# Kernel tuning notes

Hardware: AMD Instinct MI355X
Metric: run time of the kernel (lower is better)

## Reference

```python
import jax, jax.numpy as jnp
from jax import lax
import numpy as np

D_MODEL = 1024
BATCH = 2
SEQ = 8192
DEPTH = 1

D_MIX = D_MODEL
ROPE_THETA = 500000.0
Q_BLOCK = 128
NSA_HEADS = 8
NSA_KV_GROUPS = 2
NSA_HPG = NSA_HEADS // NSA_KV_GROUPS
NSA_HEAD_DIM = 64
NSA_ROPE_DIM = NSA_HEAD_DIM // 4
CMP_BLOCK = 32
CMP_STRIDE = 16
CMP_HIDDEN = 4 * NSA_HEAD_DIM
SLC_BLOCK = 64
SLC_TOPK = 16
WINDOW = 512
FORCE_SCORE = 1e9
MLA_HEADS = 8
MLA_NOPE_DIM = 64
MLA_ROPE_DIM = 32
MLA_V_DIM = 64
MLA_Q_RANK = 384
MLA_KV_RANK = 256
D_FF = 2816
ALPHA = (2.0 * DEPTH) ** 0.25
BETA = (8.0 * DEPTH) ** -0.25
N_MOD = 9
EPS = 1e-5

NSA_Q = NSA_HEADS * NSA_HEAD_DIM
NSA_KV = NSA_KV_GROUPS * NSA_HEAD_DIM
NSA_GATE = 3 * NSA_HEADS
IN_SIZES = [NSA_Q] + [NSA_KV] * 6 + [NSA_GATE, MLA_Q_RANK, MLA_KV_RANK, MLA_ROPE_DIM]
D_IN = sum(IN_SIZES)


def layer_norm(x, g, b):
    xf = x.astype(jnp.float32)
    mu = jnp.mean(xf, -1, keepdims=True)
    var = jnp.mean(jnp.square(xf - mu), -1, keepdims=True)
    return ((xf - mu) * lax.rsqrt(var + EPS) * g + b).astype(x.dtype)


def rms_norm(x, g):
    xf = x.astype(jnp.float32)
    return (xf * lax.rsqrt(jnp.mean(xf * xf, -1, keepdims=True) + EPS) * g).astype(x.dtype)


def rope(x, pos, dim):
    half = dim // 2
    inv = ROPE_THETA ** (-jnp.arange(half, dtype=jnp.float32) / half)
    ang = pos.astype(jnp.float32)[:, None] * inv[None, :]
    cos = jnp.cos(ang).astype(x.dtype)
    sin = jnp.sin(ang).astype(x.dtype)
    x1, x2, rest = x[..., :half], x[..., half:dim], x[..., dim:]
    return jnp.concatenate([x1 * cos - x2 * sin, x2 * cos + x1 * sin, rest], axis=-1)


def masked_softmax(s, mask):
    s = jnp.where(mask, s.astype(jnp.float32), -jnp.inf)
    m = jnp.max(s, -1, keepdims=True)
    m = jnp.where(jnp.isfinite(m), m, 0.0)
    e = jnp.where(mask, jnp.exp(s - m), 0.0)
    return e / jnp.maximum(jnp.sum(e, -1, keepdims=True), 1e-30)


def swiglu(u, wg, wu, wd):
    return (jax.nn.silu(u @ wg) * (u @ wu)) @ wd


def compress(kv, pos_emb, w1, w2):
    T = kv.shape[2]
    n_cmp = (T - CMP_BLOCK) // CMP_STRIDE + 1
    idx = np.arange(n_cmp)[:, None] * CMP_STRIDE + np.arange(CMP_BLOCK)[None, :]
    blocks = kv[:, :, idx] + pos_emb
    flat = blocks.reshape(blocks.shape[:3] + (CMP_BLOCK * NSA_HEAD_DIM,))
    return jax.nn.gelu(flat @ w1) @ w2


def gather_blocks(blocks, idx):
    return jax.vmap(jax.vmap(lambda kb, ix: kb[ix]))(blocks, idx)


def nsa_mixer(q, kc, vc, ks, vs, kw, vw, gate_logits, pos,
              cmp_k_pos, cmp_k_w1, cmp_k_w2, cmp_v_pos, cmp_v_w1, cmp_v_w2):
    B, T, _ = q.shape
    nb = T // Q_BLOCK
    scale = NSA_HEAD_DIM ** -0.5
    q = q.reshape(B, T, NSA_KV_GROUPS, NSA_HPG, NSA_HEAD_DIM).transpose(0, 2, 3, 1, 4)
    q = rope(q, pos, NSA_ROPE_DIM)
    gates = jax.nn.sigmoid(gate_logits.reshape(B, T, NSA_KV_GROUPS, NSA_HPG, 3).transpose(0, 2, 3, 1, 4))

    def kv_heads(a):
        return a.reshape(B, T, NSA_KV_GROUPS, NSA_HEAD_DIM).transpose(0, 2, 1, 3)

    kc, vc, ks, vs, kw, vw = [kv_heads(a) for a in (kc, vc, ks, vs, kw, vw)]
    kc, ks, kw = rope(kc, pos, NSA_ROPE_DIM), rope(ks, pos, NSA_ROPE_DIM), rope(kw, pos, NSA_ROPE_DIM)

    k_cmp = compress(kc, cmp_k_pos, cmp_k_w1, cmp_k_w2)
    v_cmp = compress(vc, cmp_v_pos, cmp_v_w1, cmp_v_w2)
    n_cmp = k_cmp.shape[2]
    cmp_start = np.arange(n_cmp) * CMP_STRIDE
    cmp_end = jnp.asarray(cmp_start + CMP_BLOCK - 1)
    n_slc = T // SLC_BLOCK
    n_sel = min(SLC_TOPK, n_slc)
    slc_start = np.arange(n_slc) * SLC_BLOCK
    overlap = jnp.asarray(((cmp_start[:, None] < slc_start[None, :] + SLC_BLOCK) &
                           (cmp_start[:, None] + CMP_BLOCK > slc_start[None, :])).astype(np.float32))
    ks_blk = ks.reshape(B, NSA_KV_GROUPS, n_slc, SLC_BLOCK, NSA_HEAD_DIM)
    vs_blk = vs.reshape(B, NSA_KV_GROUPS, n_slc, SLC_BLOCK, NSA_HEAD_DIM)
    pad = ((0, 0), (0, 0), (WINDOW, 0), (0, 0))
    kw_pad, vw_pad = jnp.pad(kw, pad), jnp.pad(vw, pad)
    jj = jnp.arange(n_slc)

    def block(args):
        i, qb, gb = args
        t = i * Q_BLOCK + jnp.arange(Q_BLOCK)
        s = jnp.einsum('bghqd,bgnd->bghqn', qb, k_cmp) * scale
        p_cmp = masked_softmax(s, cmp_end[None, :] <= t[:, None])
        o_cmp = jnp.einsum('bghqn,bgnd->bghqd', p_cmp.astype(v_cmp.dtype), v_cmp)
        imp = jnp.einsum('bghqn,nj->bgqj', p_cmp, overlap)
        cur = t // SLC_BLOCK
        causal_blk = (jj[None, :] * SLC_BLOCK) <= t[:, None]
        forced = (jj[None, :] == 0) | (jj[None, :] == cur[:, None]) | (jj[None, :] == cur[:, None] - 1)
        imp = jnp.where(forced & causal_blk, FORCE_SCORE, jnp.where(causal_blk, imp, -1.0))
        _, sel = lax.top_k(imp, n_sel)
        k_sel = gather_blocks(ks_blk, sel).reshape(B, NSA_KV_GROUPS, Q_BLOCK, n_sel * SLC_BLOCK, NSA_HEAD_DIM)
        v_sel = gather_blocks(vs_blk, sel).reshape(B, NSA_KV_GROUPS, Q_BLOCK, n_sel * SLC_BLOCK, NSA_HEAD_DIM)
        sel_pos = (sel[..., None] * SLC_BLOCK + jnp.arange(SLC_BLOCK)).reshape(B, NSA_KV_GROUPS, Q_BLOCK, n_sel * SLC_BLOCK)
        m_sel = (sel_pos <= t[None, None, :, None])[:, :, None]
        s = jnp.einsum('bghqd,bgqkd->bghqk', qb, k_sel) * scale
        p_sel = masked_softmax(s, m_sel)
        o_sel = jnp.einsum('bghqk,bgqkd->bghqd', p_sel.astype(v_sel.dtype), v_sel)
        kwb = lax.dynamic_slice_in_dim(kw_pad, i * Q_BLOCK, WINDOW + Q_BLOCK, axis=2)
        vwb = lax.dynamic_slice_in_dim(vw_pad, i * Q_BLOCK, WINDOW + Q_BLOCK, axis=2)
        s_pos = i * Q_BLOCK - WINDOW + jnp.arange(WINDOW + Q_BLOCK)
        diff = t[:, None] - s_pos[None, :]
        m_win = (s_pos[None, :] >= 0) & (diff >= 0) & (diff < WINDOW)
        s = jnp.einsum('bghqd,bgkd->bghqk', qb, kwb) * scale
        p_win = masked_softmax(s, m_win)
        o_win = jnp.einsum('bghqk,bgkd->bghqd', p_win.astype(vwb.dtype), vwb)
        gb = gb.astype(qb.dtype)
        return gb[..., 0:1] * o_cmp + gb[..., 1:2] * o_sel + gb[..., 2:3] * o_win

    qbs = jnp.moveaxis(q.reshape(B, NSA_KV_GROUPS, NSA_HPG, nb, Q_BLOCK, NSA_HEAD_DIM), 3, 0)
    gbs = jnp.moveaxis(gates.reshape(B, NSA_KV_GROUPS, NSA_HPG, nb, Q_BLOCK, 3), 3, 0)
    out = lax.map(block, (jnp.arange(nb), qbs, gbs))
    out = jnp.moveaxis(out, 0, 3).reshape(B, NSA_KV_GROUPS, NSA_HPG, T, NSA_HEAD_DIM)
    return out.transpose(0, 3, 1, 2, 4).reshape(B, T, NSA_HEADS * NSA_HEAD_DIM)


def mla_mixer(cq, ckv, k_rope, pos, q_norm_g, kv_norm_g, w_uq, w_ukv):
    B, T, _ = cq.shape
    nb = T // Q_BLOCK
    scale = (MLA_NOPE_DIM + MLA_ROPE_DIM) ** -0.5
    q = (rms_norm(cq, q_norm_g) @ w_uq).reshape(B, T, MLA_HEADS, MLA_NOPE_DIM + MLA_ROPE_DIM).transpose(0, 2, 1, 3)
    q_nope, q_rope = q[..., :MLA_NOPE_DIM], rope(q[..., MLA_NOPE_DIM:], pos, MLA_ROPE_DIM)
    kv = (rms_norm(ckv, kv_norm_g) @ w_ukv).reshape(B, T, MLA_HEADS, MLA_NOPE_DIM + MLA_V_DIM).transpose(0, 2, 1, 3)
    k_nope, v = kv[..., :MLA_NOPE_DIM], kv[..., MLA_NOPE_DIM:]
    k_rope = rope(k_rope, pos, MLA_ROPE_DIM)
    key_pos = jnp.arange(T)

    def block(args):
        i, qn, qr = args
        t = i * Q_BLOCK + jnp.arange(Q_BLOCK)
        s = (jnp.einsum('bhqd,bhkd->bhqk', qn, k_nope) + jnp.einsum('bhqd,bkd->bhqk', qr, k_rope)) * scale
        p = masked_softmax(s, key_pos[None, :] <= t[:, None])
        return jnp.einsum('bhqk,bhkd->bhqd', p.astype(v.dtype), v)

    qn_b = jnp.moveaxis(q_nope.reshape(B, MLA_HEADS, nb, Q_BLOCK, MLA_NOPE_DIM), 2, 0)
    qr_b = jnp.moveaxis(q_rope.reshape(B, MLA_HEADS, nb, Q_BLOCK, MLA_ROPE_DIM), 2, 0)
    out = lax.map(block, (jnp.arange(nb), qn_b, qr_b))
    out = jnp.moveaxis(out, 0, 2).reshape(B, MLA_HEADS, T, MLA_V_DIM)
    return out.transpose(0, 2, 1, 3).reshape(B, T, MLA_HEADS * MLA_V_DIM)


def setup_inputs(seed: int = 0) -> dict:
    key = jax.random.key(seed)
    ks = jax.random.split(key, 24)
    n = lambda k, shape, s: jax.random.normal(k, shape, jnp.float32) * s
    L = DEPTH
    return {
        "x": n(ks[0], (BATCH, SEQ, D_MODEL), 1.0),
        "c": n(ks[1], (BATCH, D_MODEL), 1.0),
        "w_ada": n(ks[2], (L, D_MODEL, N_MOD * D_MODEL), 0.25 * D_MODEL ** -0.5),
        "b_ada": n(ks[3], (L, N_MOD * D_MODEL), 0.01),
        "ln_g": 1.0 + n(ks[4], (L, 3, D_MODEL), 0.02),
        "ln_b": n(ks[5], (L, 3, D_MODEL), 0.02),
        "ffn1_wg": n(ks[6], (L, D_MODEL, D_FF), D_MODEL ** -0.5),
        "ffn1_wu": n(ks[7], (L, D_MODEL, D_FF), D_MODEL ** -0.5),
        "ffn1_wd": n(ks[8], (L, D_FF, D_MODEL), BETA * D_FF ** -0.5),
        "w_in": n(ks[9], (L, D_MODEL, D_IN), D_MODEL ** -0.5),
        "cmp_k_pos": n(ks[10], (L, CMP_BLOCK, NSA_HEAD_DIM), 0.02),
        "cmp_k_w1": n(ks[11], (L, CMP_BLOCK * NSA_HEAD_DIM, CMP_HIDDEN), (CMP_BLOCK * NSA_HEAD_DIM) ** -0.5),
        "cmp_k_w2": n(ks[12], (L, CMP_HIDDEN, NSA_HEAD_DIM), CMP_HIDDEN ** -0.5),
        "cmp_v_pos": n(ks[13], (L, CMP_BLOCK, NSA_HEAD_DIM), 0.02),
        "cmp_v_w1": n(ks[14], (L, CMP_BLOCK * NSA_HEAD_DIM, CMP_HIDDEN), (CMP_BLOCK * NSA_HEAD_DIM) ** -0.5),
        "cmp_v_w2": n(ks[15], (L, CMP_HIDDEN, NSA_HEAD_DIM), CMP_HIDDEN ** -0.5),
        "mla_q_norm": 1.0 + n(ks[16], (L, MLA_Q_RANK), 0.02),
        "mla_kv_norm": 1.0 + n(ks[17], (L, MLA_KV_RANK), 0.02),
        "mla_w_uq": n(ks[18], (L, MLA_Q_RANK, MLA_HEADS * (MLA_NOPE_DIM + MLA_ROPE_DIM)), MLA_Q_RANK ** -0.5),
        "mla_w_ukv": n(ks[19], (L, MLA_KV_RANK, MLA_HEADS * (MLA_NOPE_DIM + MLA_V_DIM)), MLA_KV_RANK ** -0.5),
        "w_out": n(ks[20], (L, D_MIX, D_MODEL), BETA * D_MIX ** -0.5),
# ... rest of the reference not shown
```

## Files before the change

kernel.hip:

```cpp
#include <hip/hip_runtime.h>
#include <hip/hip_cooperative_groups.h>
#include <cstdio>
#include <cstdint>
#include <cmath>
namespace cg = cooperative_groups;
namespace pg8 {
#define PG8_LAS __attribute__((address_space(3)))
typedef unsigned short bf16_t;
typedef short bf16x8 __attribute__((ext_vector_type(8)));
typedef float f32x4 __attribute__((ext_vector_type(4)));
typedef unsigned u32x4 __attribute__((ext_vector_type(4)));
constexpr int BM = 256, BK = 64, HALF = 128, HTB = HALF * BK * 2  , STAGE_BYTES = 8 * HTB, NXCD = 8, WGM = 8;

__host__ __device__ __forceinline__ int lds_byte(int r, int c) { const int st = (r >> 4) * 2 + (c >> 5), rr = r & 15, cc = c & 31, ob = rr * 64 + cc * 2; return st * 1024 + (ob ^ (((ob >> 9) & 1) << 5)); }
__host__ __device__ __forceinline__ void stage_rc(int b, int& R, int& C) { const int st = b / 1024, sb = b % 1024, swz = sb ^ (((sb >> 9) & 1) << 5); R = (st >> 1) * 16 + swz / 64; C = (st & 1) * 32 + (swz % 64) / 2; }
__host__ __device__ __forceinline__ int perm32(int rho) { const int n = rho >> 4, i = rho & 15; return 8 * (i >> 2) + 4 * n + (i & 3); }

struct Unit { int pm, pn; };
struct Gemm { const bf16_t* A; const bf16_t* Bt; int M, N, K; };

struct StaticOrder {
    int nM, nN, nwg, G, c;
    __host__ __device__ void init(int M, int N, int G_, int c_) { nM = M / BM; nN = N / BM; nwg = nM * nN; G = G_; c = c_; }
    __host__ __device__ bool next(int i, Unit& u) const {
// ... 152 lines not shown
#undef PG8_SA
#undef PG8_SB
#undef PG8_STAGE
#undef PG8_LDA
#undef PG8_LDB
#undef PG8_MMA
#undef PG8_WAIT_V
#undef PG8_WAIT_L
#undef PG8_BAR
#undef PG8_SCHED
}
}

#define LAS __attribute__((address_space(3)))
typedef unsigned short bf16;
typedef unsigned v4u __attribute__((ext_vector_type(4)));
typedef unsigned v2u __attribute__((ext_vector_type(2)));
typedef float f32x4 __attribute__((ext_vector_type(4)));
typedef short bf16x8 __attribute__((ext_vector_type(8)));
typedef short s16x4 __attribute__((ext_vector_type(4)));
#define LDS_WAIT() asm volatile("s_waitcnt lgkmcnt(0)" ::: "memory")

constexpr int BATCH = 2, T = 8192, D = 1024, M = BATCH * T, FF = 2816, DIN = 1976, DINP = 2048, NMOD = 9 * D;
constexpr float ALPHA = 1.18920711500272f;
constexpr float LN_EPS = 1e-5f;
constexpr float QS_NSA = 0.125f * 1.4426950408889634f;
constexpr float QS_MLA = 0.10206207261596575f * 1.4426950408889634f;
constexpr int LDS_BYTES = 147456;
constexpr int NTHREADS = 512;

constexpr size_t MiB = 1u << 20;
constexpr size_t WS_CTL = 832 * 1024, CTL_BYTES = 16 * 1024;
constexpr size_t WS_MOD = 0, WS_POSB = 128 * 1024, WS_CS8 = 256 * 1024, WS_CS16 = 57 * MiB;
constexpr size_t WS_WGU1 = 1 * MiB, WS_WD1 = 12 * MiB, WS_WGU2 = 18 * MiB, WS_WD2 = 29 * MiB, WS_WIN = 35 * MiB, WS_WOUT = 39 * MiB, WS_WUQ = 41 * MiB, WS_WUKV = 42 * MiB,
                 WS_W1K = 43 * MiB, WS_W1V = 44 * MiB, WS_KCMP = 45 * MiB, WS_VCMP = 45 * MiB + 512 * 1024, WS_YK = 46 * MiB, WS_YV = 50 * MiB, WS_GATES = 54 * MiB, WS_KR = 56 * MiB,
                 WS_U = 58 * MiB, WS_BIG = 90 * MiB;
constexpr size_t WS_HFF = WS_BIG, WS_H = WS_BIG, WS_QMLA = WS_BIG, WS_KVMLA = WS_BIG + 24 * MiB, WS_QN = WS_BIG + 64 * MiB, WS_KV6 = WS_BIG + 80 * MiB, WS_CQN = WS_BIG + 104 * MiB, WS_CKVN = WS_BIG + 116 * MiB;
constexpr size_t KV6_SEG = (size_t)BATCH * 2 * T * 64;
constexpr size_t WS_END = WS_BIG + 124 * MiB;
static_assert(WS_END <= 256 * MiB, "ws map");

struct Args { const float* in[24]; float* out; unsigned char* ws; double inv8[8]; double inv16[16]; };

__device__ __forceinline__ float wave_sum(float v) {
#pragma unroll
    for (int o = 1; o < 64; o <<= 1) v += __shfl_xor(v, o);
    return v;
}
__device__ __forceinline__ unsigned f2bf(float f) { unsigned u = __builtin_bit_cast(unsigned, f); return (u + 0x7fffu + ((u >> 16) & 1u)) >> 16; }
__device__ __forceinline__ unsigned pk2(float lo, float hi) { return f2bf(lo) | (f2bf(hi) << 16); }
__device__ __forceinline__ float bf2f(unsigned short h) { return __builtin_bit_cast(float, (unsigned)h << 16); }
__device__ __forceinline__ void rope_cs(int pos, double invrev, float& c, float& s) {
    double a = (double)pos * invrev; a -= __builtin_floor(a); const float f = (float)a;
    s = __builtin_amdgcn_sinf(f); c = __builtin_amdgcn_cosf(f);
}

namespace pg8 {
struct EpiSwiglu {
    static constexpr bool PERM = true, AFTER_DRAIN = false;
    bf16_t* O; int ldc;
    __device__ __forceinline__ void operator()(const f32x4 (&acc)[2][2][4][2], const Unit& u, int wr, int wc, int fr, int fq) const {
        const int row0 = u.pm * BM + wr * 64 + fr, col0 = u.pn * 128 + wc * 32 + 8 * fq;
#pragma unroll
        for (int ai = 0; ai < 2; ++ai)
#pragma unroll
            for (int m = 0; m < 4; ++m) {
                bf16_t* rowp = O + (size_t)(row0 + ai * HALF + m * 16) * ldc + col0;
                float h[8];
#pragma unroll
                for (int n = 0; n < 2; ++n)
#pragma unroll
                    for (int e = 0; e < 4; ++e) { const float g = acc[ai][0][m][n][e], up = acc[ai][1][m][n][e]; h[4 * n + e] = g * __builtin_amdgcn_rcpf(1.f + __expf(-g)) * up; }
                u32x4 w; w.x = cvt_pk_bf16(h[0], h[1]); w.y = cvt_pk_bf16(h[2], h[3]); w.z = cvt_pk_bf16(h[4], h[5]); w.w = cvt_pk_bf16(h[6], h[7]);
                *(u32x4*)rowp = w;
            }
    }
};
struct EpiResid {
    static constexpr bool PERM = false, AFTER_DRAIN = false;
    const float* xin; float* out; const float* gate; float coef;
    __device__ __forceinline__ void operator()(const f32x4 (&acc)[2][2][4][2], const Unit& u, int wr, int wc, int fr, int fq) const {
        const int row0 = u.pm * BM + wr * 64 + fr, col0 = u.pn * BM + wc * 32 + 4 * fq;
#pragma unroll
        for (int ai = 0; ai < 2; ++ai)
#pragma unroll
            for (int m = 0; m < 4; ++m) {
                const int row = row0 + ai * HALF + m * 16; const int b = row >> 13;
#pragma unroll
                for (int bj = 0; bj < 2; ++bj)
#pragma unroll
                    for (int n = 0; n < 2; ++n) {
                        const int col = col0 + bj * HALF + n * 16;
                        const f32x4 gv = *(const f32x4*)(gate + (size_t)b * 9216 + col);
                        const f32x4 xv = *(const f32x4*)(xin + (size_t)row * 1024 + col);
                        const f32x4 o = xv * ALPHA + (gv + 1.0f) * coef * acc[ai][bj][m][n];
                        *(f32x4*)(out + (size_t)row * 1024 + col) = o;
                    }
            }
    }
};
struct EpiF32 {
    static constexpr bool PERM = false, AFTER_DRAIN = false;
    float* out; int ldc;
    __device__ __forceinline__ void operator()(const f32x4 (&acc)[2][2][4][2], const Unit& u, int wr, int wc, int fr, int fq) const {
        const int row0 = u.pm * BM + wr * 64 + fr, col0 = u.pn * BM + wc * 32 + 4 * fq;
#pragma unroll
        for (int ai = 0; ai < 2; ++ai)
#pragma unroll
            for (int m = 0; m < 4; ++m)
#pragma unroll
                for (int bj = 0; bj < 2; ++bj)
#pragma unroll
                    for (int n = 0; n < 2; ++n) *(f32x4*)(out + (size_t)(row0 + ai * HALF + m * 16) * ldc + col0 + bj * HALF + n * 16) = acc[ai][bj][m][n];
    }
};
struct EpiQmla {
    static constexpr bool PERM = false, AFTER_DRAIN = false;
    bf16_t* O; const float* cst;
    __device__ __forceinline__ void operator()(const f32x4 (&acc)[2][2][4][2], const Unit& u, int wr, int wc, int fr, int fq) const {
        const int row0 = u.pm * BM + wr * 64 + fr, col0 = u.pn * BM + wc * 32 + 4 * fq;
        if (u.pn < 2) {
#pragma unroll
            for (int ai = 0; ai < 2; ++ai)
#pragma unroll
                for (int m = 0; m < 4; ++m)
#pragma unroll
                    for (int bj = 0; bj < 2; ++bj)
#pragma unroll
                        for (int n = 0; n < 2; ++n) { const f32x4 v = acc[ai][bj][m][n] * QS_MLA; unsigned lo = cvt_pk_bf16(v[0], v[1]), hi = cvt_pk_bf16(v[2], v[3]);
                            unsigned long long w = (unsigned long long)lo | ((unsigned long long)hi << 32);
                            *(unsigned long long*)(O + (size_t)(row0 + ai * HALF + m * 16) * 768 + col0 + bj * HALF + n * 16) = w; }
        } else {
#pragma unroll
            for (int ai = 0; ai < 2; ++ai)
#pragma unroll
                for (int m = 0; m < 4; ++m) {
                    const int row = row0 + ai * HALF + m * 16; const int pos = row & 8191;
                    const f32x4 cs = *(const f32x4*)(cst + (size_t)pos * 32 + 4 * fq), sn = *(const f32x4*)(cst + (size_t)pos * 32 + 16 + 4 * fq);
#pragma unroll
                    for (int bj = 0; bj < 2; ++bj) {
                        const f32x4 x1 = acc[ai][bj][m][0], x2 = acc[ai][bj][m][1];
                        const f32x4 o1 = (x1 * cs - x2 * sn) * QS_MLA, o2 = (x2 * cs + x1 * sn) * QS_MLA;
                        bf16_t* p = O + (size_t)row * 768 + col0 + bj * HALF;
                        *(unsigned long long*)(p) = (unsigned long long)cvt_pk_bf16(o1[0], o1[1]) | ((unsigned long long)cvt_pk_bf16(o1[2], o1[3]) << 32);
                        *(unsigned long long*)(p + 16) = (unsigned long long)cvt_pk_bf16(o2[0], o2[1]) | ((unsigned long long)cvt_pk_bf16(o2[2], o2[3]) << 32);
                    }
                }
        }
    }
};
}

namespace att {
constexpr int OFF_K = 0, OFF_V = 13312, OFF_SEL = 22528, OFF_IMP = 23552, OFF_OC = OFF_IMP + 64 * 132 * 4, OFF_END = OFF_OC + 8 * 512 * 16;
static_assert(OFF_END <= 147456 && OFF_OC % 16 == 0, "attention LDS map");
constexpr int VSTR = 72, ISTR = 132;
enum { CAUSAL = 0, WINDOW = 1, CMP = 2, SEL = 3 };
constexpr float NEG = -1e30f;

template <int DQK> struct Stage { v4u k0, k1, v; };

template <int DQK> __device__ __forceinline__ void stage_load(Stage<DQK>& s, const bf16* K0, int p0, const bf16* K1, int p1, const bf16* V, int pv, int tile, bool withV, int tid) {
    { const int key = tid >> 3, c = tid & 7; s.k0 = *(const v4u*)(K0 + (size_t)(64 * tile + key) * p0 + 8 * c); }
    if (DQK == 96) { if (tid < 256) { const int key = tid >> 2, c = tid & 3; s.k1 = *(const v4u*)(K1 + (size_t)(64 * tile + key) * p1 + 8 * c); } }
    if (withV) { const int w = tid >> 6, ky = tid & 63; s.v = *(const v4u*)(V + (size_t)(64 * tile + ky) * pv + 8 * w); }
}
template <int DQK> __device__ __forceinline__ void stage_store(const Stage<DQK>& s, LAS unsigned char* lds, bool withV, int tid) {
    constexpr int KSTR = DQK + 8;
    { const int key = tid >> 3, c = tid & 7; *(LAS v4u*)(lds + OFF_K + (key * KSTR + 8 * c) * 2) = s.k0; }
    if (DQK == 96) { if (tid < 256) { const int key = tid >> 2, c = tid & 3; *(LAS v4u*)(lds + OFF_K + (key * KSTR + 64 + 8 * c) * 2) = s.k1; } }
    if (withV) { const int w = tid >> 6, ky = tid & 63; LAS unsigned short* vt = (LAS unsigned short*)(lds + OFF_V);
#pragma unroll
        for (int e = 0; e < 8; ++e) vt[(8 * w + e) * VSTR + ky] = (unsigned short)((s.v[e >> 1] >> (16 * (e & 1))) & 0xffffu); }
}

template <int DQK> __device__ __forceinline__ void qk_tile(LAS unsigned char* lds, const bf16x8 (&qf)[DQK / 32], f32x4 (&s)[4], int fr, int fq) {
    constexpr int KSTR = DQK + 8, NKS = DQK / 32;
#pragma unroll
    for (int ss = 0; ss < 4; ++ss) {
        s[ss] = (f32x4){0.f, 0.f, 0.f, 0.f};
#pragma unroll
        for (int ks = 0; ks < NKS; ++ks) {
            const bf16x8 kf = *(const LAS bf16x8*)(lds + OFF_K + ((16 * ss + fr) * KSTR + 32 * ks + 8 * fq) * 2);
            s[ss] = __builtin_amdgcn_mfma_f32_16x16x32_bf16(kf, qf[ks], s[ss], 0, 0, 0);
        }
    }
}
template <int MODE> __device__ __forceinline__ bool key_ok(int kpos, int tpos, bool rowsel) {
    if (MODE == CAUSAL) return kpos <= tpos;
    if (MODE == WINDOW) return kpos <= tpos && kpos + 512 > tpos;
    if (MODE == CMP) return 16 * kpos + 31 <= tpos;
    return rowsel && kpos <= tpos;
}
template <int DQK, int MODE> __device__ __forceinline__ void qt_tile(LAS unsigned char* lds, const bf16x8 (&qf)[DQK / 32], int kbase, int tpos, bool rowsel, float& m, float& l, f32x4 (&o)[4], int fr, int fq) {
    f32x4 s[4];
    __builtin_amdgcn_sched_barrier(0);
    qk_tile<DQK>(lds, qf, s, fr, fq);
    __builtin_amdgcn_sched_barrier(0);
    float mx = NEG;
#pragma unroll
    for (int ss = 0; ss < 4; ++ss)
#pragma unroll
        for (int i = 0; i < 4; ++i) { const bool ok = key_ok<MODE>(kbase + 16 * ss + 4 * fq + i, tpos, rowsel); const float v = ok ? s[ss][i] : NEG; s[ss][i] = v; mx = fmaxf(mx, v); }
    mx = fmaxf(mx, __shfl_xor(mx, 16)); mx = fmaxf(mx, __shfl_xor(mx, 32));
    const float mnew = fmaxf(m, mx);
    const float alpha = __builtin_amdgcn_exp2f(m - mnew);
    float rs = 0.f;
#pragma unroll
    for (int ss = 0; ss < 4; ++ss)
#pragma unroll
        for (int i = 0; i < 4; ++i) { const float v = s[ss][i]; const float p = (v > -1e29f) ? __builtin_amdgcn_exp2f(v - mnew) : 0.f; s[ss][i] = p; rs += p; }
    l = l * alpha + rs; m = mnew;
#pragma unroll
    for (int dt = 0; dt < 4; ++dt) o[dt] = o[dt] * alpha;
    bf16x8 pb[2];
#pragma unroll
    for (int j = 0; j < 2; ++j) {
        const unsigned a0 = pk2(s[2 * j][0], s[2 * j][1]), a1 = pk2(s[2 * j][2], s[2 * j][3]), a2 = pk2(s[2 * j + 1][0], s[2 * j + 1][1]), a3 = pk2(s[2 * j + 1][2], s[2 * j + 1][3]);
        const v4u w = (v4u){a0, a1, a2, a3}; pb[j] = __builtin_bit_cast(bf16x8, w);
    }
    __builtin_amdgcn_sched_barrier(0);
#pragma unroll
    for (int dt = 0; dt < 4; ++dt)
#pragma unroll
        for (int j = 0; j < 2; ++j) {
            const LAS unsigned char* vp = lds + OFF_V + ((16 * dt + fr) * VSTR + 32 * j + 4 * fq) * 2;
            const v2u lo = *(const LAS v2u*)vp, hi = *(const LAS v2u*)(vp + 32);
            const v4u w = (v4u){lo.x, lo.y, hi.x, hi.y};
            o[dt] = __builtin_amdgcn_mfma_f32_16x16x32_bf16(__builtin_bit_cast(bf16x8, w), pb[j], o[dt], 0, 0, 0);
        }
    __builtin_amdgcn_sched_barrier(0);
}

template <int DQK, int MODE> __device__ __forceinline__ void attn_pass(LAS unsigned char* lds, const bf16* K0, int p0, const bf16* K1, int p1, const bf16* V, int pv, int tlo, int thi,
        const bf16x8 (&qf)[2][DQK / 32], const int (&tpos)[2], const int (&tok)[2], int wave_tmax, f32x4 (&o)[2][4], float (&mfin)[2], float (&linv)[2], int tid, int fr, int fq) {
    asm volatile("" : "+v"(tid)); asm volatile("" : "+s"(K0), "+s"(V)); if (DQK == 96) asm volatile("" : "+s"(K1));
    fr = tid & 15; fq = (tid & 63) >> 4;
    float m[2] = {NEG, NEG}, l[2] = {0.f, 0.f};
#pragma unroll
    for (int i = 0; i < 2; ++i)
#pragma unroll
        for (int dt = 0; dt < 4; ++dt) o[i][dt] = (f32x4){0.f, 0.f, 0.f, 0.f};
    Stage<DQK> st;
    stage_load<DQK>(st, K0, p0, K1, p1, V, pv, tlo, true, tid);
    for (int t = tlo; t <= thi; ++t) {
        __syncthreads();
        stage_store<DQK>(st, lds, true, tid);
        __syncthreads();
        if (t < thi) stage_load<DQK>(st, K0, p0, K1, p1, V, pv, t + 1, true, tid);
        const int kbase = 64 * t;
        const bool skip = (MODE == CMP) ? (16 * kbase + 31 > wave_tmax) : (kbase > wave_tmax);
        if (!skip) {
#pragma unroll
            for (int i = 0; i < 2; ++i) {
                bool rowsel = true;
                if (MODE == SEL) { const unsigned w = ((const LAS unsigned*)(lds + OFF_SEL))[tok[i] * 4 + (t >> 5)]; rowsel = ((w >> (t & 31)) & 1u) != 0u; if (!__any(rowsel ? 1 : 0)) continue; }
                qt_tile<DQK, MODE>(lds, qf[i], kbase, tpos[i], rowsel, m[i], l[i], o[i], fr, fq);
            }
        }
    }
#pragma unroll
    for (int i = 0; i < 2; ++i) {
        float lt = l[i]; lt += __shfl_xor(lt, 16); lt += __shfl_xor(lt, 32);
        const float iv = lt > 0.f ? 1.0f / lt : 0.f;
        mfin[i] = m[i]; linv[i] = iv;
#pragma unroll
        for (int dt = 0; dt < 4; ++dt) o[i][dt] = o[i][dt] * iv;
    }
}

struct NsaPtrs { const bf16 *QN, *KV6, *KCMP, *VCMP; const float* GATES; bf16* OCAT; };

__device__ __forceinline__ void nsa_load_q(const bf16* QN, int b, int g, int tid, int t0, bf16x8 (&qf)[2][2]) {
    asm volatile("" : "+v"(tid)); asm volatile("" : "+s"(QN));
    const int wave = tid >> 6, fr = tid & 15, fq = (tid & 63) >> 4, hh = fr >> 2;
#pragma unroll
    for (int i = 0; i < 2; ++i) {
        const size_t mrow = (size_t)b * T + t0 + 8 * wave + 4 * i + (fr & 3);
        const bf16* qrow = QN + mrow * 512 + (g * 4 + hh) * 64;
#pragma unroll
        for (int ks = 0; ks < 2; ++ks) qf[i][ks] = *(const bf16x8*)(qrow + 32 * ks + 8 * fq);
    }
}
__device__ __forceinline__ void nsa_item(LAS unsigned char* lds, const NsaPtrs& P, int b, int g, int qb, int tid) {
    const int wave = tid >> 6, lane = tid & 63, fr = lane & 15, fq = lane >> 4, hh = fr >> 2;
    const int t0 = 64 * qb; const size_t bg = (size_t)(b * 2 + g);
    int tpos[2], tok[2];
#pragma unroll
    for (int i = 0; i < 2; ++i) { tok[i] = 8 * wave + 4 * i + (fr & 3); tpos[i] = t0 + tok[i]; }
    const int wave_tmax = t0 + 8 * wave + 7;
    LAS float* imp = (LAS float*)(lds + OFF_IMP);
    LAS f32x4* ocl = (LAS f32x4*)(lds + OFF_OC);
    for (int idx = tid; idx < 64 * ISTR; idx += NTHREADS) imp[idx] = 0.f;
    bf16x8 qf[2][2]; f32x4 o[2][4]; float mf[2], li[2];
    const bf16* Kc = P.KCMP + bg * 512 * 64; const bf16* Vc = P.VCMP + bg * 512 * 64;
    const int thi_c = ((t0 + 63 - 31) >> 4) >> 6;
    nsa_load_q(P.QN, b, g, tid, t0, qf);
    attn_pass<64, CMP>(lds, Kc, 64, nullptr, 0, Vc, 64, 0, thi_c, qf, tpos, tok, wave_tmax, o, mf, li, tid, fr, fq);
#pragma unroll
    for (int i = 0; i < 2; ++i) { const float gc = P.GATES[((size_t)b * T + tpos[i]) * 24 + g * 12 + hh * 3 + 0];
#pragma unroll
        for (int dt = 0; dt < 4; ++dt) ocl[(i * 4 + dt) * NTHREADS + tid] = o[i][dt] * gc; }
#ifndef NSA_NO_IMP
    int tid_i = tid; asm volatile("" : "+v"(tid_i)); const int fr_i = tid_i & 15, fq_i = (tid_i & 63) >> 4; asm volatile("" : "+s"(Kc));
    for (int t = 0; t <= thi_c; ++t) {
        __syncthreads();
        { const int key = tid_i >> 3, c = tid_i & 7; *(LAS v4u*)(lds + OFF_K + (key * 72 + 8 * c) * 2) = *(const v4u*)(Kc + (size_t)(64 * t + key) * 64 + 8 * c); }
        __syncthreads();
        if (16 * (64 * t) + 31 > wave_tmax) continue;
#pragma unroll
        for (int i = 0; i < 2; ++i) {
            f32x4 s[4];
            qk_tile<64>(lds, qf[i], s, fr_i, fq_i);
#pragma unroll
            for (int ss = 0; ss < 4; ++ss) {
                float a = 0.f, b3 = 0.f;
#pragma unroll
                for (int e = 0; e < 4; ++e) { const int n = 64 * t + 16 * ss + 4 * fq_i + e; const float p = (16 * n + 31 <= tpos[i]) ? __builtin_amdgcn_exp2f(s[ss][e] - mf[i]) * li[i] : 0.f; a += p; if (e == 3) b3 = p; }
                a += __shfl_xor(a, 4); a += __shfl_xor(a, 8); b3 += __shfl_xor(b3, 4); b3 += __shfl_xor(b3, 8);
                if (fr_i < 4) { const int jp = 16 * t + 4 * ss + fq_i;
                    __hip_atomic_fetch_add(imp + tok[i] * ISTR + jp, a, __ATOMIC_RELAXED, __HIP_MEMORY_SCOPE_WORKGROUP);
                    __hip_atomic_fetch_add(imp + tok[i] * ISTR + jp + 1, b3, __ATOMIC_RELAXED, __HIP_MEMORY_SCOPE_WORKGROUP); }
            }
        }
    }
#endif
    __syncthreads();
#ifndef NSA_NO_TOPK
    {
        int tid_k = tid; asm volatile("" : "+v"(tid_k)); const int tk = tid_k >> 3, part = tid_k & 7;
        float v[16]; int cnt[16];
#pragma unroll
        for (int jj = 0; jj < 16; ++jj) { const int j = part * 16 + jj; const bool causal = j <= qb, forced = (j == 0) || (j == qb) || (j == qb - 1);
            const float val = !causal ? -1.0f : (forced ? 1e9f : imp[tk * ISTR + j]); v[jj] = val; cnt[jj] = 0; }
        __syncthreads();
#pragma unroll
        for (int jj = 0; jj < 16; ++jj) imp[tk * ISTR + part * 16 + jj] = v[jj];
        __syncthreads();
        for (int k = 0; k <= qb; ++k) { const float vk = imp[tk * ISTR + k];
#pragma unroll
            for (int jj = 0; jj < 16; ++jj) { const int j = part * 16 + jj; cnt[jj] += ((vk > v[jj]) || (vk == v[jj] && k < j)) ? 1 : 0; } }
        unsigned bits = 0u;
#pragma unroll
        for (int jj = 0; jj < 16; ++jj) { const int j = part * 16 + jj; if (j <= qb && cnt[jj] < 16) bits |= (1u << jj); }
        ((LAS unsigned short*)(lds + OFF_SEL))[tk * 8 + part] = (unsigned short)bits;
    }
#endif
    __syncthreads();
#ifndef NSA_NO_SEL
    nsa_load_q(P.QN, b, g, tid, t0, qf);
    attn_pass<64, SEL>(lds, P.KV6 + 2 * KV6_SEG + bg * T * 64, 64, nullptr, 0, P.KV6 + 3 * KV6_SEG + bg * T * 64, 64, 0, qb, qf, tpos, tok, wave_tmax, o, mf, li, tid, fr, fq);
#pragma unroll
    for (int i = 0; i < 2; ++i) { const float gs = P.GATES[((size_t)b * T + tpos[i]) * 24 + g * 12 + hh * 3 + 1];
#pragma unroll
        for (int dt = 0; dt < 4; ++dt) ocl[(i * 4 + dt) * NTHREADS + tid] += o[i][dt] * gs; }
#endif
    nsa_load_q(P.QN, b, g, tid, t0, qf);
    attn_pass<64, WINDOW>(lds, P.KV6 + 4 * KV6_SEG + bg * T * 64, 64, nullptr, 0, P.KV6 + 5 * KV6_SEG + bg * T * 64, 64, (qb >= 8 ? qb - 8 : 0), qb, qf, tpos, tok, wave_tmax, o, mf, li, tid, fr, fq);
#pragma unroll
    for (int i = 0; i < 2; ++i) {
        const float gw = P.GATES[((size_t)b * T + tpos[i]) * 24 + g * 12 + hh * 3 + 2];
        bf16* orow = P.OCAT + ((size_t)b * T + tpos[i]) * 1024 + (g * 4 + hh) * 64 + 4 * fq;
#pragma unroll
        for (int dt = 0; dt < 4; ++dt) { const f32x4 r = ocl[(i * 4 + dt) * NTHREADS + tid] + o[i][dt] * gw;
            *(unsigned long long*)(orow + 16 * dt) = (unsigned long long)pk2(r[0], r[1]) | ((unsigned long long)pk2(r[2], r[3]) << 32); }
    }
}

struct MlaPtrs { const bf16 *QMLA, *KVMLA, *KR; bf16* OCAT; };
__device__ __forceinline__ void mla_item(LAS unsigned char* lds, const MlaPtrs& P, int b, int h, int qb, int tid) {
    const int wave = tid >> 6, lane = tid & 63, fr = lane & 15, fq = lane >> 4;
    const int t0 = 256 * qb;
    int tpos[2], tok[2]; bf16x8 qf[2][3];
#pragma unroll
    for (int i = 0; i < 2; ++i) {
        tok[i] = 0; tpos[i] = t0 + 32 * wave + 16 * i + fr;
        const bf16* qrow = P.QMLA + ((size_t)b * T + tpos[i]) * 768;
        qf[i][0] = *(const bf16x8*)(qrow + h * 64 + 8 * fq); qf[i][1] = *(const bf16x8*)(qrow + h * 64 + 32 + 8 * fq); qf[i][2] = *(const bf16x8*)(qrow + 512 + h * 32 + 8 * fq);
    }
    const int wave_tmax = t0 + 32 * wave + 31;
    f32x4 o[2][4]; float mf[2], li[2];
    const bf16* kv = P.KVMLA + (size_t)b * T * 1024;
    attn_pass<96, CAUSAL>(lds, kv + h * 64, 1024, P.KR + (size_t)b * T * 32, 32, kv + 512 + h * 64, 1024, 0, 4 * qb + 3, qf, tpos, tok, wave_tmax, o, mf, li, tid, fr, fq);
#pragma unroll
    for (int i = 0; i < 2; ++i) {
        bf16* orow = P.OCAT + ((size_t)b * T + tpos[i]) * 1024 + 512 + h * 64 + 4 * fq;
#pragma unroll
        for (int dt = 0; dt < 4; ++dt) { const f32x4 r = o[i][dt];
            *(unsigned long long*)(orow + 16 * dt) = (unsigned long long)pk2(r[0], r[1]) | ((unsigned long long)pk2(r[2], r[3]) << 32); }
    }
}
}

__device__ __forceinline__ void tr_item(const float* W, int N, int k0, int n0, bf16* WT, int Kd, int drow0, int dk0, LAS float* scr, int lane) {
#pragma unroll 8
    for (int i = 0; i < 32; ++i) { const int kk = 2 * i + (lane >> 5); const int n = n0 + (lane & 31); scr[kk * 33 + (lane & 31)] = (n < N) ? W[(size_t)(k0 + kk) * N + n] : 0.f; }
    LDS_WAIT();
    const int c = lane & 7;
#pragma unroll
    for (int j = 0; j < 4; ++j) { const int n = (lane >> 3) + 8 * j; const LAS float* s = scr + (8 * c) * 33 + n;
        v4u o; o.x = pk2(s[0 * 33], s[1 * 33]); o.y = pk2(s[2 * 33], s[3 * 33]); o.z = pk2(s[4 * 33], s[5 * 33]); o.w = pk2(s[6 * 33], s[7 * 33]);
        *(v4u*)(WT + (size_t)(drow0 + n) * Kd + dk0 + 8 * c) = o; }
    LDS_WAIT();
}

template <bool DO_LN, bool DO_U> __device__ __forceinline__ void row_pass(const float* xin, float* xout, const float* lng, const float* lnb, const float* mod, int sh_off, int sc_off, bf16* U, int gw, int NGW, int lane) {
    for (int m = gw; m < M; m += NGW) {
        const int b = m >> 13;
        const f32x4* xr = (const f32x4*)(xin + (size_t)m * D) + lane;
        f32x4 v[4];
#pragma unroll
        for (int j = 0; j < 4; ++j) v[j] = xr[64 * j];
        if (DO_LN) {
            float s = 0.f;
#pragma unroll
            for (int j = 0; j < 4; ++j) s += (v[j].x + v[j].y) + (v[j].z + v[j].w);
            const float mean = wave_sum(s) * (1.f / D); float s2 = 0.f;
#pragma unroll
            for (int j = 0; j < 4; ++j) { v[j] = v[j] - mean; s2 += (v[j].x * v[j].x + v[j].y * v[j].y) + (v[j].z * v[j].z + v[j].w * v[j].w); }
            const float rstd = 1.f / sqrtf(wave_sum(s2) * (1.f / D) + LN_EPS);
            f32x4* xo = (f32x4*)(xout + (size_t)m * D) + lane;
#pragma unroll
            for (int j = 0; j < 4; ++j) { const f32x4 gg = *((const f32x4*)lng + lane + 64 * j), bb = *((const f32x4*)lnb + lane + 64 * j); v[j] = v[j] * rstd * gg + bb; xo[64 * j] = v[j]; }
        }
        if (DO_U) {
            const f32x4* shp = (const f32x4*)(mod + (size_t)b * NMOD + sh_off) + lane; const f32x4* scp = (const f32x4*)(mod + (size_t)b * NMOD + sc_off) + lane;
            unsigned long long* o8 = (unsigned long long*)(U + (size_t)m * D) + lane;
#pragma unroll
            for (int j = 0; j < 4; ++j) { const f32x4 u = v[j] * (scp[64 * j] + 1.0f) + shp[64 * j];
                o8[64 * j] = (unsigned long long)pk2(u.x, u.y) | ((unsigned long long)pk2(u.z, u.w) << 32); }
        }
    }
}

#define GAS __attribute__((address_space(1)))
#define XB_TMO      128
#define XB_XCNT(j)  (256  + 64 * (j))
#define XB_XSUB(j)  (1280 + 64 * (j))
#define XB_XGEN(j)  (2304 + 64 * (j))
#define XB_TOP      3328
#define XB_TOPGEN   3392
#define XCD_BAR_WORDS 3456
#define XB_SPIN_CAP (1u << 18)

__device__ __forceinline__ unsigned xb_ld(unsigned* p)              { return __hip_atomic_load(p, __ATOMIC_RELAXED, __HIP_MEMORY_SCOPE_AGENT); }
__device__ __forceinline__ unsigned xb_add(unsigned* p, unsigned v) { return __hip_atomic_fetch_add(p, v, __ATOMIC_RELAXED, __HIP_MEMORY_SCOPE_AGENT); }
__device__ __forceinline__ unsigned xb_xcc_id() { return (unsigned)__builtin_amdgcn_s_getreg((3 << 11) | 20) & 0xFu; }
#define XB_SPIN(cond, bar) do { unsigned _sp = 0; while (cond) { __builtin_amdgcn_s_sleep(1); \
    if ((++_sp & 255u) == 0u) { if (xb_ld(&(bar)[XB_TMO])) break; if (_sp > XB_SPIN_CAP) { atomicAdd(&(bar)[XB_TMO], 1u); break; } } } } while (0)

struct XcdBarrier {
    unsigned* bar; unsigned x;
    volatile LAS unsigned* st;
};

__device__ __forceinline__ XcdBarrier xcd_barrier_post(unsigned* bar, volatile LAS unsigned* st) {
    XcdBarrier b; b.bar = bar; b.x = xb_xcc_id(); b.st = st;
    if (threadIdx.x == 0) (void)xb_add(&bar[XB_XCNT(b.x)], 1u);
    return b;
}
__device__ __forceinline__ void xcd_barrier_complete(unsigned* bar, unsigned x, unsigned& nloc, unsigned& nx) {
    const unsigned G = gridDim.x * gridDim.y * gridDim.z;
    unsigned sum, cnt, mine, sp = 0u;
    for (;;) {
        sum = 0u; cnt = 0u; mine = 0u;
#pragma unroll
        for (unsigned j = 0; j < 16; ++j) { const unsigned c = xb_ld(&bar[XB_XCNT(j)]); sum += c; cnt += (c > 0u) ? 1u : 0u; mine = (j == x) ? c : mine; }
        if (sum == G) break;
        __builtin_amdgcn_s_sleep(1);
        if ((++sp & 255u) == 0u) { if (xb_ld(&bar[XB_TMO])) break; if (sp > XB_SPIN_CAP) { atomicAdd(&bar[XB_TMO], 1u); break; } }
    }
    nloc = mine > 0u ? mine : 1u; nx = cnt > 0u ? cnt : 1u;
}

__device__ __forceinline__ void xcd_barrier(const XcdBarrier& b) {
    asm volatile("s_waitcnt vmcnt(0)" ::: "memory");
    __syncthreads();
    if (threadIdx.x == 0) {
        unsigned* bar = b.bar;
        __builtin_amdgcn_s_waitcnt(0);
        unsigned nloc = b.st[0], nx = b.st[1];
        if (nloc == 0u) { xcd_barrier_complete(bar, b.x, nloc, nx); b.st[0] = nloc; b.st[1] = nx; }
        const unsigned old = xb_add(&bar[XB_XSUB(b.x)], 1u);
        const unsigned gen = old / nloc;
        if (old + 1u == (gen + 1u) * nloc) {
            __builtin_amdgcn_fence(__ATOMIC_RELEASE, "agent");
            asm volatile("s_waitcnt vmcnt(0)" ::: "memory");
            const unsigned og = xb_add(&bar[XB_TOP], 1u);
            const unsigned tg = og / nx;
            if (og + 1u == (tg + 1u) * nx) xb_add(&bar[XB_TOPGEN], 1u);
            else XB_SPIN(xb_ld(&bar[XB_TOPGEN]) == tg, bar);
            __builtin_amdgcn_fence(__ATOMIC_ACQUIRE, "agent");
            xb_add(&bar[XB_XGEN(b.x)], 1u);
            asm volatile("s_waitcnt vmcnt(0)" ::: "memory");
        } else {
            XB_SPIN(xb_ld(&bar[XB_XGEN(b.x)]) == gen, bar);
            __builtin_amdgcn_fence(__ATOMIC_ACQUIRE, "agent");
            asm volatile("s_waitcnt vmcnt(0)" ::: "memory");
        }
    }
    __syncthreads();
}

__global__ void __launch_bounds__(NTHREADS, 2) mega_fwd(Args a_unused) {
    extern __shared__ __attribute__((aligned(16))) unsigned char lds_raw[];
    cg::grid_group grid = cg::this_grid();
    (void)a_unused;
    { volatile LAS unsigned* misc = (volatile LAS unsigned*)((LAS unsigned char*)lds_raw + LDS_BYTES - 64);
      if (threadIdx.x < 16) misc[threadIdx.x] = 0u;
      __syncthreads();
      (void)xcd_barrier_post((unsigned*)((const Args*)__builtin_amdgcn_kernarg_segment_ptr())->ws + WS_CTL / 4, misc + 8); }
#define PH_BEGIN { const Args* ap = (const Args*)__builtin_amdgcn_kernarg_segment_ptr(); asm volatile("" : "+s"(ap)); unsigned char* ws; { const unsigned long long w_ = (unsigned long long)ap->ws; const unsigned lo_ = __builtin_amdgcn_readfirstlane((unsigned)w_), hi_ = __builtin_amdgcn_readfirstlane((unsigned)(w_ >> 32)); ws = (unsigned char*)(((unsigned long long)hi_ << 32) | lo_); } asm volatile("" : "+s"(ws)); \
    LAS unsigned char* lds = (LAS unsigned char*)lds_raw; const int tid = threadIdx.x, lane = tid & 63, wave = __builtin_amdgcn_readfirstlane(tid >> 6); \
    const int G = gridDim.x, bx = blockIdx.x, gw = bx * 8 + wave, NGW = G * 8; (void)lane; (void)gw; (void)NGW; (void)lds;
#define PH_END } { XcdBarrier b_; b_.bar = (unsigned*)((const Args*)__builtin_amdgcn_kernarg_segment_ptr())->ws + WS_CTL / 4; b_.x = xb_xcc_id(); b_.st = (volatile LAS unsigned*)((LAS unsigned char*)lds_raw + LDS_BYTES - 64) + 8; xcd_barrier(b_); }
#define mod ((float*)(ws + WS_MOD))
#define posb ((float*)(ws + WS_POSB))
#define CS8 ((float*)(ws + WS_CS8))
#define CS16 ((float*)(ws + WS_CS16))
#define Wgu1 ((bf16*)(ws + WS_WGU1))
#define Wd1 ((bf16*)(ws + WS_WD1))
#define Wgu2 ((bf16*)(ws + WS_WGU2))
#define Wd2 ((bf16*)(ws + WS_WD2))
#define Win ((bf16*)(ws + WS_WIN))
#define Wout ((bf16*)(ws + WS_WOUT))
#define Wuq ((bf16*)(ws + WS_WUQ))
#define Wukv ((bf16*)(ws + WS_WUKV))
#define W1k ((bf16*)(ws + WS_W1K))
#define W1v ((bf16*)(ws + WS_W1V))
#define KCMP ((bf16*)(ws + WS_KCMP))
#define VCMP ((bf16*)(ws + WS_VCMP))
#define YK ((float*)(ws + WS_YK))
#define YV ((float*)(ws + WS_YV))
#define GATES ((float*)(ws + WS_GATES))
#define KR ((bf16*)(ws + WS_KR))
#define U ((bf16*)(ws + WS_U))
// ... 310 lines not shown
```

Before: 2.126 ms.

## Double-buffer attention K/V tiles and add unmasked fast path to softmax

Attention K/V staging moves to two LDS buffers, so the next tile is stored while the current one is computed, and each iteration needs one barrier instead of two. Tiles that are fully visible to every row of a wave skip per-key masking through a FULL template path. Online-softmax rescaling is skipped when no row's max grows, and row reductions use permlane swaps and native bf16 pack conversions. The risks are larger LDS use, which can lower occupancy, and subtle masking or rescale correctness when the running max is still at its initial NEG value.

```diff
diff --git a/kernel.hip b/kernel.hip
--- a/kernel.hip
+++ b/kernel.hip
@@ -328,8 +328,8 @@
 }
 
 namespace att {
-constexpr int OFF_K = 0, OFF_V = 13312, OFF_SEL = 22528, OFF_IMP = 23552, OFF_OC = OFF_IMP + 64 * 132 * 4, OFF_END = OFF_OC + 8 * 512 * 16;
-static_assert(OFF_END <= 147456 && OFF_OC % 16 == 0, "attention LDS map");
+constexpr int OFF_K = 0, OFF_V = 13312, BUFSZ = 22528, OFF_SEL = 2 * BUFSZ, OFF_IMP = OFF_SEL + 1024, OFF_OC = OFF_IMP + 64 * 132 * 4, OFF_END = OFF_OC + 8 * 512 * 16;
+static_assert(OFF_END <= 147456 - 64 && OFF_OC % 16 == 0, "attention LDS map");
 constexpr int VSTR = 72, ISTR = 132;
 enum { CAUSAL = 0, WINDOW = 1, CMP = 2, SEL = 3 };
 constexpr float NEG = -1e30f;
@@ -368,34 +368,50 @@
     if (MODE == CMP) return 16 * kpos + 31 <= tpos;
     return rowsel && kpos <= tpos;
 }
-template <int DQK, int MODE> __device__ __forceinline__ void qt_tile(LAS unsigned char* lds, const bf16x8 (&qf)[DQK / 32], int kbase, int tpos, bool rowsel, float& m, float& l, f32x4 (&o)[4], int fr, int fq) {
+typedef float f32x2_t __attribute__((ext_vector_type(2))); typedef __bf16 bf16x2_t __attribute__((ext_vector_type(2)));
+__device__ __forceinline__ unsigned cvtpk(float lo, float hi) { f32x2_t v = {lo, hi}; bf16x2_t b = __builtin_convertvector(v, bf16x2_t); return __builtin_bit_cast(unsigned, b); }
+__device__ __forceinline__ float rows_max(float v) {
+    auto a = __builtin_amdgcn_permlane16_swap(__float_as_uint(v), __float_as_uint(v), false, false); v = fmaxf(__uint_as_float(a[0]), __uint_as_float(a[1]));
+    auto c = __builtin_amdgcn_permlane32_swap(__float_as_uint(v), __float_as_uint(v), false, false); return fmaxf(__uint_as_float(c[0]), __uint_as_float(c[1]));
+}
+__device__ __forceinline__ float rows_sum(float v) {
+    auto a = __builtin_amdgcn_permlane16_swap(__float_as_uint(v), __float_as_uint(v), false, false); v = __uint_as_float(a[0]) + __uint_as_float(a[1]);
+    auto c = __builtin_amdgcn_permlane32_swap(__float_as_uint(v), __float_as_uint(v), false, false); return __uint_as_float(c[0]) + __uint_as_float(c[1]);
+}
+template <int DQK, int MODE, bool FULL> __device__ __forceinline__ void qt_tile(LAS unsigned char* lds, const bf16x8 (&qf)[DQK / 32], int kbase, int tpos, bool rowsel, float& m, float& l, f32x4 (&o)[4], int fr, int fq) {
     f32x4 s[4];
-    __builtin_amdgcn_sched_barrier(0);
     qk_tile<DQK>(lds, qf, s, fr, fq);
-    __builtin_amdgcn_sched_barrier(0);
-    float mx = NEG;
+    float mx;
+    if (FULL) {
+        mx = fmaxf(fmaxf(s[0][0], s[0][1]), fmaxf(s[0][2], s[0][3]));
+#pragma unroll
+        for (int ss = 1; ss < 4; ++ss) mx = fmaxf(mx, fmaxf(fmaxf(s[ss][0], s[ss][1]), fmaxf(s[ss][2], s[ss][3])));
+    } else {
+        mx = NEG;
+#pragma unroll
+        for (int ss = 0; ss < 4; ++ss)
+#pragma unroll
+            for (int i = 0; i < 4; ++i) { const bool ok = key_ok<MODE>(kbase + 16 * ss + 4 * fq + i, tpos, rowsel); const float v = ok ? s[ss][i] : NEG; s[ss][i] = v; mx = fmaxf(mx, v); }
+    }
+    mx = rows_max(mx);
+    if (__any(mx > m ? 1 : 0)) {
+        const float mnew = fmaxf(m, mx); const float alpha = __builtin_amdgcn_exp2f(m - mnew);
+        l *= alpha; m = mnew;
+#pragma unroll
+        for (int dt = 0; dt < 4; ++dt) o[dt] = o[dt] * alpha;
+    }
+    float rs = 0.f;
 #pragma unroll
     for (int ss = 0; ss < 4; ++ss)
 #pragma unroll
-        for (int i = 0; i < 4; ++i) { const bool ok = key_ok<MODE>(kbase + 16 * ss + 4 * fq + i, tpos, rowsel); const float v = ok ? s[ss][i] : NEG; s[ss][i] = v; mx = fmaxf(mx, v); }
-    mx = fmaxf(mx, __shfl_xor(mx, 16)); mx = fmaxf(mx, __shfl_xor(mx, 32));
-    const float mnew = fmaxf(m, mx);
-    const float alpha = __builtin_amdgcn_exp2f(m - mnew);
-    float rs = 0.f;
-#pragma unroll
-    for (int ss = 0; ss < 4; ++ss)
-#pragma unroll
-        for (int i = 0; i < 4; ++i) { const float v = s[ss][i]; const float p = (v > -1e29f) ? __builtin_amdgcn_exp2f(v - mnew) : 0.f; s[ss][i] = p; rs += p; }
-    l = l * alpha + rs; m = mnew;
-#pragma unroll
-    for (int dt = 0; dt < 4; ++dt) o[dt] = o[dt] * alpha;
+        for (int i = 0; i < 4; ++i) { const float v = s[ss][i]; float p = __builtin_amdgcn_exp2f(v - m); if (!FULL && MODE != CAUSAL) p = (v > -1e29f) ? p : 0.f; s[ss][i] = p; rs += p; }
+    l += rs;
     bf16x8 pb[2];
 #pragma unroll
     for (int j = 0; j < 2; ++j) {
-        const unsigned a0 = pk2(s[2 * j][0], s[2 * j][1]), a1 = pk2(s[2 * j][2], s[2 * j][3]), a2 = pk2(s[2 * j + 1][0], s[2 * j + 1][1]), a3 = pk2(s[2 * j + 1][2], s[2 * j + 1][3]);
-        const v4u w = (v4u){a0, a1, a2, a3}; pb[j] = __builtin_bit_cast(bf16x8, w);
-    }
-    __builtin_amdgcn_sched_barrier(0);
+        const v4u w = (v4u){cvtpk(s[2 * j][0], s[2 * j][1]), cvtpk(s[2 * j][2], s[2 * j][3]), cvtpk(s[2 * j + 1][0], s[2 * j + 1][1]), cvtpk(s[2 * j + 1][2], s[2 * j + 1][3])};
+        pb[j] = __builtin_bit_cast(bf16x8, w);
+    }
 #pragma unroll
     for (int dt = 0; dt < 4; ++dt)
 #pragma unroll
@@ -405,11 +421,10 @@
             const v4u w = (v4u){lo.x, lo.y, hi.x, hi.y};
             o[dt] = __builtin_amdgcn_mfma_f32_16x16x32_bf16(__builtin_bit_cast(bf16x8, w), pb[j], o[dt], 0, 0, 0);
         }
-    __builtin_amdgcn_sched_barrier(0);
 }
 
 template <int DQK, int MODE> __device__ __forceinline__ void attn_pass(LAS unsigned char* lds, const bf16* K0, int p0, const bf16* K1, int p1, const bf16* V, int pv, int tlo, int thi,
-        const bf16x8 (&qf)[2][DQK / 32], const int (&tpos)[2], const int (&tok)[2], int wave_tmax, f32x4 (&o)[2][4], float (&mfin)[2], float (&linv)[2], int tid, int fr, int fq) {
+        const bf16x8 (&qf)[2][DQK / 32], const int (&tpos)[2], const int (&tok)[2], int wave_tmin, int wave_tmax, f32x4 (&o)[2][4], float (&mfin)[2], float (&linv)[2], int tid, int fr, int fq) {
     asm volatile("" : "+v"(tid)); asm volatile("" : "+s"(K0), "+s"(V)); if (DQK == 96) asm volatile("" : "+s"(K1));
     fr = tid & 15; fq = (tid & 63) >> 4;
     float m[2] = {NEG, NEG}, l[2] = {0.f, 0.f};
@@ -419,25 +434,30 @@
         for (int dt = 0; dt < 4; ++dt) o[i][dt] = (f32x4){0.f, 0.f, 0.f, 0.f};
     Stage<DQK> st;
     stage_load<DQK>(st, K0, p0, K1, p1, V, pv, tlo, true, tid);
+    stage_store<DQK>(st, lds, true, tid);
+    __syncthreads();
     for (int t = tlo; t <= thi; ++t) {
-        __syncthreads();
-        stage_store<DQK>(st, lds, true, tid);
-        __syncthreads();
+        LAS unsigned char* buf = lds + ((t - tlo) & 1) * BUFSZ;
         if (t < thi) stage_load<DQK>(st, K0, p0, K1, p1, V, pv, t + 1, true, tid);
         const int kbase = 64 * t;
         const bool skip = (MODE == CMP) ? (16 * kbase + 31 > wave_tmax) : (kbase > wave_tmax);
         if (!skip) {
+            bool full = (MODE == CMP) ? (16 * (kbase + 63) + 31 <= wave_tmin) : (kbase + 63 <= wave_tmin);
+            if (MODE == WINDOW) full = full && (kbase + 512 > wave_tmax);
 #pragma unroll
             for (int i = 0; i < 2; ++i) {
-                bool rowsel = true;
-                if (MODE == SEL) { const unsigned w = ((const LAS unsigned*)(lds + OFF_SEL))[tok[i] * 4 + (t >> 5)]; rowsel = ((w >> (t & 31)) & 1u) != 0u; if (!__any(rowsel ? 1 : 0)) continue; }
-                qt_tile<DQK, MODE>(lds, qf[i], kbase, tpos[i], rowsel, m[i], l[i], o[i], fr, fq);
-            }
-        }
+                bool rowsel = true; bool fl = full;
+                if (MODE == SEL) { const unsigned w = ((const LAS unsigned*)(lds + OFF_SEL))[tok[i] * 4 + (t >> 5)]; rowsel = ((w >> (t & 31)) & 1u) != 0u; if (!__any(rowsel ? 1 : 0)) continue; fl = full && __all(rowsel ? 1 : 0); }
+                if (fl) qt_tile<DQK, MODE, true>(buf, qf[i], kbase, tpos[i], rowsel, m[i], l[i], o[i], fr, fq);
+                else qt_tile<DQK, MODE, false>(buf, qf[i], kbase, tpos[i], rowsel, m[i], l[i], o[i], fr, fq);
+            }
+        }
+        if (t < thi) stage_store<DQK>(st, lds + (((t - tlo) & 1) ^ 1) * BUFSZ, true, tid);
+        __syncthreads();
     }
 #pragma unroll
     for (int i = 0; i < 2; ++i) {
-        float lt = l[i]; lt += __shfl_xor(lt, 16); lt += __shfl_xor(lt, 32);
+        const float lt = rows_sum(l[i]);
         const float iv = lt > 0.f ? 1.0f / lt : 0.f;
         mfin[i] = m[i]; linv[i] = iv;
 #pragma unroll
@@ -464,7 +484,7 @@
     int tpos[2], tok[2];
 #pragma unroll
     for (int i = 0; i < 2; ++i) { tok[i] = 8 * wave + 4 * i + (fr & 3); tpos[i] = t0 + tok[i]; }
-    const int wave_tmax = t0 + 8 * wave + 7;
+    const int wave_tmin = t0 + 8 * wave, wave_tmax = t0 + 8 * wave + 7;
     LAS float* imp = (LAS float*)(lds + OFF_IMP);
     LAS f32x4* ocl = (LAS f32x4*)(lds + OFF_OC);
     for (int idx = tid; idx < 64 * ISTR; idx += NTHREADS) imp[idx] = 0.f;
@@ -472,7 +492,7 @@
     const bf16* Kc = P.KCMP + bg * 512 * 64; const bf16* Vc = P.VCMP + bg * 512 * 64;
     const int thi_c = ((t0 + 63 - 31) >> 4) >> 6;
     nsa_load_q(P.QN, b, g, tid, t0, qf);
-    attn_pass<64, CMP>(lds, Kc, 64, nullptr, 0, Vc, 64, 0, thi_c, qf, tpos, tok, wave_tmax, o, mf, li, tid, fr, fq);
+    attn_pass<64, CMP>(lds, Kc, 64, nullptr, 0, Vc, 64, 0, thi_c, qf, tpos, tok, wave_tmin, wave_tmax, o, mf, li, tid, fr, fq);
 #pragma unroll
     for (int i = 0; i < 2; ++i) { const float gc = P.GATES[((size_t)b * T + tpos[i]) * 24 + g * 12 + hh * 3 + 0];
 #pragma unroll
@@ -525,14 +545,14 @@
     __syncthreads();
 #ifndef NSA_NO_SEL
     nsa_load_q(P.QN, b, g, tid, t0, qf);
-    attn_pass<64, SEL>(lds, P.KV6 + 2 * KV6_SEG + bg * T * 64, 64, nullptr, 0, P.KV6 + 3 * KV6_SEG + bg * T * 64, 64, 0, qb, qf, tpos, tok, wave_tmax, o, mf, li, tid, fr, fq);
+    attn_pass<64, SEL>(lds, P.KV6 + 2 * KV6_SEG + bg * T * 64, 64, nullptr, 0, P.KV6 + 3 * KV6_SEG + bg * T * 64, 64, 0, qb, qf, tpos, tok, wave_tmin, wave_tmax, o, mf, li, tid, fr, fq);
 #pragma unroll
     for (int i = 0; i < 2; ++i) { const float gs = P.GATES[((size_t)b * T + tpos[i]) * 24 + g * 12 + hh * 3 + 1];
 #pragma unroll
         for (int dt = 0; dt < 4; ++dt) ocl[(i * 4 + dt) * NTHREADS + tid] += o[i][dt] * gs; }
 #endif
     nsa_load_q(P.QN, b, g, tid, t0, qf);
-    attn_pass<64, WINDOW>(lds, P.KV6 + 4 * KV6_SEG + bg * T * 64, 64, nullptr, 0, P.KV6 + 5 * KV6_SEG + bg * T * 64, 64, (qb >= 8 ? qb - 8 : 0), qb, qf, tpos, tok, wave_tmax, o, mf, li, tid, fr, fq);
+    attn_pass<64, WINDOW>(lds, P.KV6 + 4 * KV6_SEG + bg * T * 64, 64, nullptr, 0, P.KV6 + 5 * KV6_SEG + bg * T * 64, 64, (qb >= 8 ? qb - 8 : 0), qb, qf, tpos, tok, wave_tmin, wave_tmax, o, mf, li, tid, fr, fq);
 #pragma unroll
     for (int i = 0; i < 2; ++i) {
         const float gw = P.GATES[((size_t)b * T + tpos[i]) * 24 + g * 12 + hh * 3 + 2];
@@ -554,10 +574,10 @@
         const bf16* qrow = P.QMLA + ((size_t)b * T + tpos[i]) * 768;
         qf[i][0] = *(const bf16x8*)(qrow + h * 64 + 8 * fq); qf[i][1] = *(const bf16x8*)(qrow + h * 64 + 32 + 8 * fq); qf[i][2] = *(const bf16x8*)(qrow + 512 + h * 32 + 8 * fq);
     }
-    const int wave_tmax = t0 + 32 * wave + 31;
+    const int wave_tmin = t0 + 32 * wave, wave_tmax = t0 + 32 * wave + 31;
     f32x4 o[2][4]; float mf[2], li[2];
     const bf16* kv = P.KVMLA + (size_t)b * T * 1024;
-    attn_pass<96, CAUSAL>(lds, kv + h * 64, 1024, P.KR + (size_t)b * T * 32, 32, kv + 512 + h * 64, 1024, 0, 4 * qb + 3, qf, tpos, tok, wave_tmax, o, mf, li, tid, fr, fq);
+    attn_pass<96, CAUSAL>(lds, kv + h * 64, 1024, P.KR + (size_t)b * T * 32, 32, kv + 512 + h * 64, 1024, 0, 4 * qb + 3, qf, tpos, tok, wave_tmin, wave_tmax, o, mf, li, tid, fr, fq);
 #pragma unroll
     for (int i = 0; i < 2; ++i) {
         bf16* orow = P.OCAT + ((size_t)b * T + tpos[i]) * 1024 + 512 + h * 64 + 4 * fq;
```

After: 1.903 ms. 10.5% less time.
